# Optimization experiments

Hardware: AMD Instinct MI355X
Metric: run time of the kernel (lower is better)

The kernel has to match this reference:

```python
"""Hybrid conditioned decoder trunk (YOCO-style dual path), DEPTH layers, post-norm DeepNorm.

Layers 0..DEPTH//2-1 (self-decoder): causal multi-scale pooling mixer + squared-ReLU MLP.
After the last pooling layer (including its MLP) one shared set of MLA key/value tensors
(compressed latent -> per-head k_nope / v, plus a single decoupled rotary key) is computed
from the residual stream; every later layer (cross-decoder) runs multi-head latent attention
with its own query path against that one shared K/V, followed by a squared-ReLU MLP.
Every sub-layer: h = x*(1+scale)+shift ; x <- LayerNorm(alpha*x + gate*f(h)), with
(shift, scale, gate) projected from a per-sequence conditioning vector c.

Inputs:  x (BATCH, SEQ, D_MODEL) f32, c (BATCH, D_MODEL) f32, positions (BATCH, SEQ) int32,
         plus parameters (see setup_inputs).
Output:  (BATCH, SEQ, D_MODEL).
"""
import jax, jax.numpy as jnp
from jax import lax

D_MODEL = 1024
BATCH = 16
SEQ = 4096
DEPTH = 4

N_A_LAYERS = DEPTH // 2
N_B_LAYERS = DEPTH - N_A_LAYERS
POOL_WINDOWS = (2, 4, 8, 16)
N_POOL_GROUPS = len(POOL_WINDOWS)
POOL_GROUP_DIM = D_MODEL // N_POOL_GROUPS
QK_NOPE_DIM = 128
QK_ROPE_DIM = 64
V_HEAD_DIM = 128
N_HEADS = D_MODEL // 128
Q_LORA_RANK = D_MODEL // 2
KV_LORA_RANK = D_MODEL // 4
ROPE_THETA = 10000.0
D_FF = 4 * D_MODEL
Q_BLOCK = 128
N_MOD = 6
DEEPNORM_ALPHA = (2.0 * DEPTH) ** 0.25
DEEPNORM_BETA = (8.0 * DEPTH) ** -0.25
LN_EPS = 1e-5
RMS_EPS = 1e-6
MAX_START = 1024
ATTN_SCALE = (QK_NOPE_DIM + QK_ROPE_DIM) ** -0.5


def layer_norm(x, g, b):
    xf = x.astype(jnp.float32)
    mu = jnp.mean(xf, axis=-1, keepdims=True)
    xc = xf - mu
    var = jnp.mean(xc * xc, axis=-1, keepdims=True)
    return (xc * lax.rsqrt(var + LN_EPS) * g + b).astype(x.dtype)


def rms_norm(x, g):
    xf = x.astype(jnp.float32)
    ms = jnp.mean(xf * xf, axis=-1, keepdims=True)
    return (xf * lax.rsqrt(ms + RMS_EPS) * g).astype(x.dtype)


def rope(x, cos, sin):
    x1, x2 = jnp.split(x, 2, axis=-1)
    return jnp.concatenate([x1 * cos - x2 * sin, x2 * cos + x1 * sin], axis=-1)


def modulate(x, shift, scale):
    return x * (1.0 + scale[:, None, :]) + shift[:, None, :]


def causal_multiscale_pool(h):
    b, s, d = h.shape
    hf = h.astype(jnp.float32)
    cs = jnp.cumsum(hf, axis=1)
    t = jnp.arange(s)
    outs = []
    for g, w in enumerate(POOL_WINDOWS):
        csg = cs[..., g * POOL_GROUP_DIM:(g + 1) * POOL_GROUP_DIM]
        shifted = jnp.pad(csg[:, :s - w], ((0, 0), (w, 0), (0, 0)))
        cnt = jnp.minimum(t + 1, w).astype(jnp.float32)[None, :, None]
        outs.append((csg - shifted) / cnt)
    pooled = jnp.concatenate(outs, axis=-1)
    return (pooled - hf).astype(h.dtype)


def pool_mixer(h, w_pool, scale):
    b, s, d = h.shape
    y = causal_multiscale_pool(h).reshape(b, s, N_POOL_GROUPS, POOL_GROUP_DIM)
    y = jnp.einsum('bsgc,gcd->bsgd', y, w_pool).reshape(b, s, d)
    return y * scale


def sq_relu_mlp(h, w1, w2):
    a = jax.nn.relu(h @ w1)
    return (a * a) @ w2


def shared_kv(x, kv_in_w, kv_norm_g, k_up_w, v_up_w, cos, sin):
    b, s, _ = x.shape
    ckr = x @ kv_in_w
    c_kv = rms_norm(ckr[..., :KV_LORA_RANK], kv_norm_g)
    k_rope = rope(ckr[..., KV_LORA_RANK:], cos, sin)
    k_nope = (c_kv @ k_up_w).reshape(b, s, N_HEADS, QK_NOPE_DIM)
    v = (c_kv @ v_up_w).reshape(b, s, N_HEADS, V_HEAD_DIM)
    return k_nope, k_rope, v


def mla_attention(h, q_down_w, q_norm_g, q_up_w, out_w, k_nope, k_rope, v, cos, sin):
    b, s, _ = h.shape
    cq = rms_norm(h @ q_down_w, q_norm_g)
    q = (cq @ q_up_w).reshape(b, s, N_HEADS, QK_NOPE_DIM + QK_ROPE_DIM)
    q_nope = q[..., :QK_NOPE_DIM]
    q_rope = rope(q[..., QK_NOPE_DIM:], cos[:, :, None, :], sin[:, :, None, :])
    nb = s // Q_BLOCK
    qn = q_nope.reshape(b, nb, Q_BLOCK, N_HEADS, QK_NOPE_DIM).transpose(1, 0, 2, 3, 4)
    qr = q_rope.reshape(b, nb, Q_BLOCK, N_HEADS, QK_ROPE_DIM).transpose(1, 0, 2, 3, 4)
    kpos = jnp.arange(s)

    def one_block(args):
        qn_b, qr_b, i = args
        sc = (jnp.einsum('bqhd,bkhd->bhqk', qn_b, k_nope)
              + jnp.einsum('bqhr,bkr->bhqk', qr_b, k_rope)).astype(jnp.float32) * ATTN_SCALE
        qpos = i * Q_BLOCK + jnp.arange(Q_BLOCK)
        mask = kpos[None, :] <= qpos[:, None]
        sc = jnp.where(mask[None, None], sc, -jnp.inf)
        p = jax.nn.softmax(sc, axis=-1).astype(v.dtype)
        return jnp.einsum('bhqk,bkhd->bqhd', p, v)

    o = lax.map(one_block, (qn, qr, jnp.arange(nb)))
    o = o.transpose(1, 0, 2, 3, 4).reshape(b, s, N_HEADS * V_HEAD_DIM)
    return o @ out_w


def setup_inputs(seed: int = 0) -> dict:
    key = jax.random.key(seed)
    ks = jax.random.split(key, 20)
    n = jax.random.normal
    f32 = jnp.float32
    D = D_MODEL
    qk_dim = QK_NOPE_DIM + QK_ROPE_DIM
    start = jax.random.randint(ks[2], (BATCH, 1), 0, MAX_START, dtype=jnp.int32)
    positions = (start + jnp.arange(SEQ, dtype=jnp.int32)[None, :]).astype(jnp.int32)
    return {
        "x": n(ks[0], (BATCH, SEQ, D), f32),
        "c": n(ks[1], (BATCH, D), f32),
        "positions": positions,
        "ada_w": n(ks[3], (DEPTH, D, N_MOD * D), f32) * (0.5 * D ** -0.5),
        "ada_b": 0.01 * n(ks[4], (DEPTH, N_MOD * D), f32),
        "ln_g": 1.0 + 0.02 * n(ks[5], (DEPTH, 2, D), f32),
        "ln_b": 0.02 * n(ks[6], (DEPTH, 2, D), f32),
        "mlp_w1": n(ks[7], (DEPTH, D, D_FF), f32) * D ** -0.5,
        "mlp_w2": n(ks[8], (DEPTH, D_FF, D), f32) * (D_FF ** -0.5 * DEEPNORM_BETA),
        "pool_w": n(ks[9], (N_A_LAYERS, N_POOL_GROUPS, POOL_GROUP_DIM, POOL_GROUP_DIM), f32)
                  * (POOL_GROUP_DIM ** -0.5 * DEEPNORM_BETA),
        "pool_scale": 1.0 + 0.1 * n(ks[10], (N_A_LAYERS, D), f32),
        "q_down_w": n(ks[11], (N_B_LAYERS, D, Q_LORA_RANK), f32) * D ** -0.5,
        "q_norm_g": 1.0 + 0.02 * n(ks[12], (N_B_LAYERS, Q_LORA_RANK), f32),
        "q_up_w": n(ks[13], (N_B_LAYERS, Q_LORA_RANK, N_HEADS * qk_dim), f32) * Q_LORA_RANK ** -0.5,
        "attn_out_w": n(ks[14], (N_B_LAYERS, N_HEADS * V_HEAD_DIM, D), f32)
                      * ((N_HEADS * V_HEAD_DIM) ** -0.5 * DEEPNORM_BETA),
        "kv_in_w": n(ks[15], (D, KV_LORA_RANK + QK_ROPE_DIM), f32) * D ** -0.5,
        "kv_norm_g": 1.0 + 0.02 * n(ks[16], (KV_LORA_RANK,), f32),
        "k_up_w": n(ks[17], (KV_LORA_RANK, N_HEADS * QK_NOPE_DIM), f32) * KV_LORA_RANK ** -0.5,
        "v_up_w": n(ks[18], (KV_LORA_RANK, N_HEADS * V_HEAD_DIM), f32)
                  * (KV_LORA_RANK ** -0.5 * DEEPNORM_BETA),
    }


def reference(x, c, positions, ada_w, ada_b, ln_g, ln_b, mlp_w1, mlp_w2, pool_w, pool_scale,
              q_down_w, q_norm_g, q_up_w, attn_out_w, kv_in_w, kv_norm_g, k_up_w, v_up_w):
    b, s, d = x.shape
    mod = (jnp.einsum('bd,ldm->blm', jax.nn.silu(c), ada_w) + ada_b[None]).reshape(b, DEPTH, N_MOD, d)
    inv_freq = ROPE_THETA ** (-jnp.arange(0, QK_ROPE_DIM, 2, dtype=jnp.float32) / QK_ROPE_DIM)
    ang = positions.astype(jnp.float32)[..., None] * inv_freq
    cos = jnp.cos(ang).astype(x.dtype)
    sin = jnp.sin(ang).astype(x.dtype)

    for l in range(DEPTH):
        shift1, scale1, gate1 = mod[:, l, 0], mod[:, l, 1], mod[:, l, 2]
        shift2, scale2, gate2 = mod[:, l, 3], mod[:, l, 4], mod[:, l, 5]
        h = modulate(x, shift1, scale1)
        if l < N_A_LAYERS:
            y = pool_mixer(h, pool_w[l], pool_scale[l])
        else:
            if l == N_A_LAYERS:
                k_nope, k_rope, v = shared_kv(x, kv_in_w, kv_norm_g, k_up_w, v_up_w, cos, sin)
            j = l - N_A_LAYERS
            y = mla_attention(h, q_down_w[j], q_norm_g[j], q_up_w[j], attn_out_w[j],
                              k_nope, k_rope, v, cos, sin)
        x = layer_norm(DEEPNORM_ALPHA * x + gate1[:, None, :] * y, ln_g[l, 0], ln_b[l, 0])
        h = modulate(x, shift2, scale2)
        y = sq_relu_mlp(h, mlp_w1[l], mlp_w2[l])
        x = layer_norm(DEEPNORM_ALPHA * x + gate2[:, None, :] * y, ln_g[l, 1], ln_b[l, 1])
    return x
```

## Files before the change

### kernel.hip

```cpp
#include <hip/hip_runtime.h>
#include <hip/hip_cooperative_groups.h>
#include <cstdio>
#include <cstdint>
namespace cg = cooperative_groups;

namespace pg8 {
#define PG8_LAS __attribute__((address_space(3)))
typedef unsigned short bf16_t;
typedef short bf16x8 __attribute__((ext_vector_type(8)));
typedef float f32x4 __attribute__((ext_vector_type(4)));
typedef float f32x2 __attribute__((ext_vector_type(2)));
typedef unsigned u32x4 __attribute__((ext_vector_type(4)));
typedef unsigned u32x2 __attribute__((ext_vector_type(2)));
constexpr int BM = 256, BK = 64, HALF = 128, HTB = HALF * BK * 2  , STAGE_BYTES = 8 * HTB, NXCD = 8, WGM = 8;

__host__ __device__ __forceinline__ int lds_byte(int r, int c) { const int st = (r >> 4) * 2 + (c >> 5), rr = r & 15, cc = c & 31, ob = rr * 64 + cc * 2; return st * 1024 + (ob ^ (((ob >> 9) & 1) << 5)); }
__host__ __device__ __forceinline__ void stage_rc(int b, int& R, int& C) { const int st = b / 1024, sb = b % 1024, swz = sb ^ (((sb >> 9) & 1) << 5); R = (st >> 1) * 16 + swz / 64; C = (st & 1) * 32 + (swz % 64) / 2; }
__host__ __device__ __forceinline__ int perm32(int rho) { const int n = rho >> 4, i = rho & 15; return 8 * (i >> 2) + 4 * n + (i & 3); }

struct Unit { int pm, pn; };
struct Gemm { const bf16_t* A; const bf16_t* Bt; int M, N, K, lda; size_t a_pn_off; };

struct StaticOrder {
    int nM, nN, nwg, G, c;
    __host__ __device__ void init(int M, int N, int G_, int c_) { nM = M / BM; nN = N / BM; nwg = nM * nN; G = G_; c = c_; }
    __host__ __device__ bool next(int i, Unit& u) const {
        const long L = (long)i * G + c; if (L >= nwg) return false;
        int wgid = (int)L; { const int q = nwg / NXCD, r = nwg % NXCD, xcd = wgid % NXCD, off = wgid / NXCD; wgid = (xcd < r ? xcd * (q + 1) : r * (q + 1) + (xcd - r) * q) + off; }
        const int nig = WGM * nN, gid = wgid / nig, fm = gid * WGM, gsz = (nM - fm) < WGM ? (nM - fm) : WGM;
        u.pm = fm + ((wgid % nig) % gsz); u.pn = (wgid % nig) / gsz; return true;
    }
    __device__ __forceinline__ void a_ready(const Unit&) const {}
    __device__ __forceinline__ void done(const Unit&) const {}
};

#define EPI_IDS() int t_ = threadIdx.x; asm volatile("" : "+v"(t_)); const int w_ = __builtin_amdgcn_readfirstlane(t_ >> 6), wr = w_ >> 2, wc = w_ & 3, fr = t_ & 15, fq = (t_ & 63) >> 4; (void)wr_; (void)wc_; (void)fr_; (void)fq_
__device__ __forceinline__ unsigned cvt_pk_bf16(float lo, float hi) { unsigned r; asm volatile("v_cvt_pk_bf16_f32 %0, %1, %2" : "=v"(r) : "v"(lo), "v"(hi)); return r; }

template <int ACT> struct EpiBf16 {
    static constexpr bool PERM = true, AFTER_DRAIN = false;
    bf16_t* O; int ldc;
    __device__ __forceinline__ void operator()(const f32x4 (&acc)[2][2][4][2], const Unit& u, int wr_, int wc_, int fr_, int fq_) const {
        EPI_IDS();
        const int row0 = u.pm * BM + wr * 64 + fr; const int col0 = u.pn * BM + wc * 32 + 8 * fq;
#pragma unroll
        for (int ai = 0; ai < 2; ++ai)
#pragma unroll
            for (int m = 0; m < 4; ++m) { bf16_t* rowp = O + (size_t)(row0 + ai * HALF + m * 16) * ldc + col0;
#pragma unroll
                for (int bj = 0; bj < 2; ++bj) { f32x4 v0 = acc[ai][bj][m][0], v1 = acc[ai][bj][m][1];
                    if (ACT == 1) {
#pragma unroll
                        for (int e = 0; e < 4; ++e) { const float a = fmaxf(v0[e], 0.f), b = fmaxf(v1[e], 0.f); v0[e] = a * a; v1[e] = b * b; } }
                    u32x4 w; w.x = cvt_pk_bf16(v0[0], v0[1]); w.y = cvt_pk_bf16(v0[2], v0[3]); w.z = cvt_pk_bf16(v1[0], v1[1]); w.w = cvt_pk_bf16(v1[2], v1[3]);
                    *(u32x4*)(rowp + bj * HALF) = w; } }
    }
};

template <int MODE2> struct EpiHead {
    static constexpr bool PERM = true, AFTER_DRAIN = false;
    bf16_t* O1; bf16_t* O2; const float* rscale; const float* cs;
    __device__ __forceinline__ void operator()(const f32x4 (&acc)[2][2][4][2], const Unit& u, int wr_, int wc_, int fr_, int fq_) const {
        EPI_IDS();
        const int row0 = u.pm * BM + wr * 64 + fr;
#pragma unroll
        for (int ai = 0; ai < 2; ++ai)
#pragma unroll
            for (int m = 0; m < 4; ++m) { const int row = row0 + ai * HALF + m * 16; const float rs = rscale[row];
#pragma unroll
                for (int bj = 0; bj < 2; ++bj) { const f32x4 v0 = acc[ai][bj][m][0] * rs, v1 = acc[ai][bj][m][1] * rs;
                    if (u.pn < 4) {
                        u32x4 w; w.x = cvt_pk_bf16(v0[0], v0[1]); w.y = cvt_pk_bf16(v0[2], v0[3]); w.z = cvt_pk_bf16(v1[0], v1[1]); w.w = cvt_pk_bf16(v1[2], v1[3]);
                        *(u32x4*)(O1 + (size_t)row * 1536 + (u.pn * 2 + bj) * 192 + wc * 32 + 8 * fq) = w;
                    } else if (MODE2 == 0) {
                        u32x4 w; w.x = cvt_pk_bf16(v0[0], v0[1]); w.y = cvt_pk_bf16(v0[2], v0[3]); w.z = cvt_pk_bf16(v1[0], v1[1]); w.w = cvt_pk_bf16(v1[2], v1[3]);
                        *(u32x4*)(O2 + (size_t)row * 1024 + (u.pn - 4) * BM + bj * HALF + wc * 32 + 8 * fq) = w;
                    } else {
                        const int head = (u.pn - 4) * 4 + bj * 2 + (wc >> 1), i0 = ((wc & 1) * 4 + fq) * 4;
                        const f32x4 c0 = *(const f32x4*)(cs + ((size_t)row * 32 + i0) * 2), c1 = *(const f32x4*)(cs + ((size_t)row * 32 + i0) * 2 + 4);
                        const float o10 = v0[0] * c0[0] - v1[0] * c0[1], o20 = v1[0] * c0[0] + v0[0] * c0[1];
                        const float o11 = v0[1] * c0[2] - v1[1] * c0[3], o21 = v1[1] * c0[2] + v0[1] * c0[3];
                        const float o12 = v0[2] * c1[0] - v1[2] * c1[1], o22 = v1[2] * c1[0] + v0[2] * c1[1];
                        const float o13 = v0[3] * c1[2] - v1[3] * c1[3], o23 = v1[3] * c1[2] + v0[3] * c1[3];
                        bf16_t* dst = O1 + (size_t)row * 1536 + head * 192 + 128 + i0;
                        u32x2 w1, w2; w1.x = cvt_pk_bf16(o10, o11); w1.y = cvt_pk_bf16(o12, o13); w2.x = cvt_pk_bf16(o20, o21); w2.y = cvt_pk_bf16(o22, o23);
                        *(u32x2*)dst = w1; *(u32x2*)(dst + 32) = w2;
                    } } }
// ... 277 lines not shown
    const unsigned voff = (unsigned)(sr * VS + sc), koff = (unsigned)(kr * KS + kc), qoff = (unsigned)((wid * QBLK + r32) * QS + hi * 8);
    const int vb0 = (int)(uintptr_t)V_lds + v_rd_base(lane);
    char* qrl = lds + QR_OFF + wid * 4096 + lane * 16;
    const bf16* Kh = cur.K; const bf16* Vh = cur.V;
#define RESC(a) do { if (__any((a) < 1.f)) { if (hi == 0) al_l[r32] = (a); asm volatile("s_waitcnt lgkmcnt(0)" ::: "memory");              \
                     for (int d_ = 0; d_ < 4; ++d_) for (int r = 0; r < 16; ++r) o[d_][r] *= al_l[crow(r, hi)]; } } while (0)
#define KBASE(t) ((t) * KVBLK)
#define MASKT(P0_, P1_, t) do { const int kb_ = KBASE(t); if (kb_ + KVBLK - 1 > qlo) mask_tile(P0_, P1_, qm - kb_, (unsigned)W); } while (0)
    constexpr int NQL = 8;
#define SEAM_K0() do { VMWN(NQL); SWRITE_HK(0); SBAR(); } while (0)
    f32x16 pA0, pA1, pB0, pB1; float mnA, mnB, alA, alB; bf16x8 pa0, pa1, pa2, pa3;
    SWRITE_HV(0); SBAR();
    if (NT > 1) SLOAD_H(Kh, Vh, KBASE(1));
    SBAR(); qkt<0>(pA0, pA1, K_lds, r32, hi, S.qr, qrl);
    MASKT(pA0, pA1, 0); partialSM(pA0, pA1, m_reg, mnA, alA);
    if (NT > 1) { VMW(); SWRITE_H(1); }
    __syncthreads();
#define HALF_STEP(PX0, PX1, mnX, alX, PY0, PY1, alY, t, KB, VB, SB) do {                                                      \
        SBAR(); qkt<KB>(PX0, PX1, K_lds, r32, hi, S.qr, qrl);                                                                       \
        finishSM(PY0, PY1, alY, l_reg, pa0, pa1, pa2, pa3); SBAR();                                                           \
        if ((t) + 1 < NT) { SLOAD_H(Kh, Vh, KBASE((t) + 1)); SBAR(); }                                                        \
        pv_tile<VB>(o, vb0, pa0, pa1, pa2, pa3); MASKT(PX0, PX1, (t)); partialSM(PX0, PX1, m_reg, mnX, alX);                  \
        __syncthreads();                                                                                                      \
        if ((t) + 1 < NT) { VMW(); SWRITE_H(SB); }                                                                            \
        RESC(alX); __syncthreads(); } while (0)
    for (int t = 1; t + 1 < NT; t += 2) {
        HALF_STEP(pB0, pB1, mnB, alB, pA0, pA1, alA, t, 1, 0, 0);
        HALF_STEP(pA0, pA1, mnA, alA, pB0, pB1, alB, t + 1, 0, 1, 1);
    }
    const bool even = (NT & 1) == 0;
    if (even) { SBAR(); qkt<1>(pB0, pB1, K_lds, r32, hi, S.qr, qrl); SBAR(); }
    SLOAD_H(nxt.K, nxt.V, kbn); SBAR();
#pragma unroll
    for (int d0 = 0; d0 < 8; ++d0) S.qr[d0] = ld8(nxt.Q + qoff + d0 * 16);
    SBAR();
    finishSM(pA0, pA1, alA, l_reg, pa0, pa1, pa2, pa3); SBAR();
    pv_tile<0>(o, vb0, pa0, pa1, pa2, pa3);
    if (even) { MASKT(pB0, pB1, NT - 1); partialSM(pB0, pB1, m_reg, mnB, alB); __syncthreads(); RESC(alB);
        finishSM(pB0, pB1, alB, l_reg, pa0, pa1, pa2, pa3); SBAR(); pv_tile<1>(o, vb0, pa0, pa1, pa2, pa3); }
    SBAR(); SEAM_K0();
    const bf16x8 tq0 = ld8(nxt.Q + qoff + 128), tq1 = ld8(nxt.Q + qoff + 144), tq2 = ld8(nxt.Q + qoff + 160), tq3 = ld8(nxt.Q + qoff + 176);
    SBAR();
    if (hi == 0) li_l[r32] = l_reg; asm volatile("s_waitcnt lgkmcnt(0)" ::: "memory");
    float rli[16];
#pragma unroll
    for (int r = 0; r < 16; ++r) rli[r] = __builtin_amdgcn_rcpf(li_l[crow(r, hi)]);
    bf16* Ow = cur.O + (size_t)(wid * QBLK) * OS;
#pragma unroll
    for (int r = 0; r < 16; ++r) { const int orow = crow(r, hi);
#pragma unroll
        for (int d0 = 0; d0 < 4; ++d0) { const float v = o[d0][r] * rli[r];
            const float vn = __builtin_bit_cast(float, __builtin_amdgcn_ds_swizzle(__builtin_bit_cast(int, v), (1 << 10) | 0x1f));
            if ((r32 & 1) == 0) *(unsigned*)(Ow + (size_t)orow * OS + d0 * 32 + r32) = cvtpk(v, vn); } }
    SBAR();
    *(bf16x8*)(qrl) = tq0; *(bf16x8*)(qrl + 1024) = tq1; *(bf16x8*)(qrl + 2048) = tq2; *(bf16x8*)(qrl + 3072) = tq3;
    __syncthreads();
#undef RESC
#undef KBASE
#undef MASKT
#undef SEAM_K0
#undef HALF_STEP
}
#undef KT
#undef VT
#undef VMW
#undef VMWN
#undef SLOAD_H
#undef SWRITE_HK
#undef SWRITE_HV
#undef SWRITE_H
}

namespace mk {
typedef unsigned short bf16;
typedef float f32x4 __attribute__((ext_vector_type(4)));
typedef float f32x2 __attribute__((ext_vector_type(2)));
typedef unsigned u32x4 __attribute__((ext_vector_type(4)));
typedef unsigned u32x2 __attribute__((ext_vector_type(2)));
constexpr int NB = 16, S = 4096, T = NB * S, D = 1024, FF = 4096, NH = 8, QR = 512, KVR = 256, NL = 4;
constexpr float ALPHA = 1.6817928305074290f;
constexpr float LN_EPS = 1e-5f, RMS_EPS = 1e-6f;
constexpr int NTHREADS = 512, NWAVES = 8;
constexpr int LDS_BYTES = 147456;
constexpr size_t MiB = 1u << 20;
constexpr size_t WS_W1T = 0, WS_W2T = 32 * MiB, WS_PWT = 64 * MiB, WS_QDT = 65 * MiB, WS_QUT = 67 * MiB, WS_AOT = 70 * MiB, WS_KVINT = 74 * MiB, WS_KVUT = 75 * MiB;
constexpr size_t WS_MOD = 76 * MiB, WS_ST = 78 * MiB, WS_RQ = 78 * MiB + 512 * 1024, WS_RKV = 78 * MiB + 768 * 1024, WS_CS = 80 * MiB;
constexpr size_t WS_K = 96 * MiB, WS_V = 288 * MiB, WS_H = 416 * MiB, WS_ACT = 544 * MiB, WS_XB = 544 * MiB, WS_Q = 544 * MiB, WS_CKR = 800 * MiB, WS_CQ = 864 * MiB, WS_END = 928 * MiB;
constexpr int HALF_T = T / 2;

struct Params {
    const float* x; const float* c; const int* pos; const float* ada_w; const float* ada_b; const float* ln_g; const float* ln_b; const float* w1; const float* w2;
    const float* pool_w; const float* pool_scale; const float* q_down; const float* q_norm_g; const float* q_up; const float* attn_out; const float* kv_in; const float* kv_norm_g;
    const float* k_up; const float* v_up; float* out; unsigned char* ws;
};

__device__ __forceinline__ unsigned f2bf(float f) { unsigned u = __builtin_bit_cast(unsigned, f); return (u + 0x7fffu + ((u >> 16) & 1u)) >> 16; }
__device__ __forceinline__ unsigned pk2(float lo, float hi) { return f2bf(lo) | (f2bf(hi) << 16); }
__device__ __forceinline__ float bf2f(unsigned short h) { return __builtin_bit_cast(float, (unsigned)h << 16); }
#define SWZ_XOR(v, o) __builtin_bit_cast(float, __builtin_amdgcn_ds_swizzle(__builtin_bit_cast(int, (v)), ((o) << 10) | 0x1f))
__device__ __forceinline__ float wave_sum(float v) {
    v += SWZ_XOR(v, 1); v += SWZ_XOR(v, 2); v += SWZ_XOR(v, 4); v += SWZ_XOR(v, 8); v += SWZ_XOR(v, 16);
    { auto rr = __builtin_amdgcn_permlane32_swap(__float_as_uint(v), __float_as_uint(v), false, false); v = __uint_as_float(rr[0]) + __uint_as_float(rr[1]); }
    return v;
}

__device__ __forceinline__ int map_row(int map, int n) {
    if (map == 0) return n;
    const int h = n / 192, d = n - h * 192;
    if (d < 128) return h * 128 + d;
    const int rd = d - 128, half = rd >> 5, i = rd & 31;
    return 1024 + h * 64 + (i >> 2) * 8 + half * 4 + (i & 3);
}
__device__ __forceinline__ void transpose_item(const float* W, int K, int N, bf16* WT, int row_off, int map, const float* kscale, float* scr, int item, int lane) {
    const int nblk = N / 32, kb = item / nblk, nb = item % nblk, k0 = 64 * kb, n0 = 32 * nb;
#pragma unroll 8
    for (int i = 0; i < 32; ++i) { const int kk = 2 * i + (lane >> 5); float v = W[(size_t)(k0 + kk) * N + n0 + (lane & 31)]; if (kscale) v *= kscale[k0 + kk]; scr[kk * 33 + (lane & 31)] = v; }
    asm volatile("s_waitcnt lgkmcnt(0)" ::: "memory");
    const int c = lane & 7;
#pragma unroll
    for (int j = 0; j < 4; ++j) { const int n = (lane >> 3) + 8 * j; const float* s = scr + (8 * c) * 33 + n;
        u32x4 o; o.x = pk2(s[0 * 33], s[1 * 33]); o.y = pk2(s[2 * 33], s[3 * 33]); o.z = pk2(s[4 * 33], s[5 * 33]); o.w = pk2(s[6 * 33], s[7 * 33]);
        *(u32x4*)(WT + (size_t)(row_off + map_row(map, n0 + n)) * K + k0 + 8 * c) = o; }
    asm volatile("s_waitcnt lgkmcnt(0)" ::: "memory");
}

__device__ __forceinline__ void p0_mod(const Params& p, unsigned char* lds, int tid, int wave, int lane, int bid, int G) {
    float* sc = (float*)lds;
    float* red = sc + 16384;
    float* mod = (float*)(p.ws + WS_MOD);
    for (int i = tid; i < 16384; i += NTHREADS) { const float v = p.c[i]; sc[i] = v / (1.f + __expf(-v)); }
    __syncthreads();
    for (int item = bid; item < 384; item += G) {
        const int gc = item * 64 + lane, l = gc / 6144, m = gc - l * 6144;
        const float* wp = p.ada_w + ((size_t)l * 1024 + wave * 128) * 6144 + m;
        const float* sp = sc + wave * 128;
        float acc[16];
#pragma unroll
        for (int b = 0; b < 16; ++b) acc[b] = 0.f;
#pragma unroll 4
        for (int k = 0; k < 128; ++k) { const float w = wp[(size_t)k * 6144];
#pragma unroll
            for (int b = 0; b < 16; ++b) acc[b] = fmaf(w, sp[b * 1024 + k], acc[b]); }
#pragma unroll
        for (int b = 0; b < 16; ++b) red[(wave * 16 + b) * 64 + lane] = acc[b];
        __syncthreads();
        for (int o = tid; o < 1024; o += NTHREADS) { const int b = o >> 6, ci = o & 63; float s = 0.f;
#pragma unroll
            for (int w = 0; w < 8; ++w) s += red[(w * 16 + b) * 64 + ci];
            const int gcc = item * 64 + ci; mod[(size_t)b * 24576 + gcc] = s + p.ada_b[gcc]; }
        __syncthreads();
    }
}

__device__ __forceinline__ void p0_cs(const Params& p, int gtid, int nthr) {
    float* cs = (float*)(p.ws + WS_CS);
    for (int idx = gtid; idx < T * 32; idx += nthr) {
        const int t = idx >> 5, i = idx & 31;
        double inv = 1.0; for (int j = 0; j < i; ++j) inv *= 0.74989420933245582730;
        const double ang = (double)p.pos[t] * inv;
        const double k = __builtin_rint(ang * 0.63661977236758134308);
        double y = __builtin_fma(-k, 1.57079632673412561417e+00, ang); y = __builtin_fma(-k, 6.07710050650619224932e-11, y);
        const double y2 = y * y;
        double sn = -1.0 / 6227020800.0; sn = sn * y2 + 1.0 / 39916800.0; sn = sn * y2 - 1.0 / 362880.0; sn = sn * y2 + 1.0 / 5040.0; sn = sn * y2 - 1.0 / 120.0; sn = sn * y2 + 1.0 / 6.0; sn = y - y * y2 * sn;
        double cn = 1.0 / 87178291200.0; cn = cn * y2 - 1.0 / 479001600.0; cn = cn * y2 + 1.0 / 3628800.0; cn = cn * y2 - 1.0 / 40320.0; cn = cn * y2 + 1.0 / 720.0; cn = cn * y2 - 1.0 / 24.0; cn = cn * y2 + 0.5; cn = 1.0 - y2 * cn;
        const int q = (int)((long long)k & 3);
        const double cc = (q == 0) ? cn : (q == 1) ? -sn : (q == 2) ? -cn : sn;
        const double ss = (q == 0) ? sn : (q == 1) ? cn : (q == 2) ? -sn : -cn;
        *(f32x2*)(cs + (size_t)idx * 2) = (f32x2){(float)cc, (float)ss};
    }
}

__device__ __forceinline__ void p0_weights(const Params& p, unsigned char* lds, int gw, int NGW, int wave, int lane) {
    float* scr = (float*)(lds + wave * 16384);
    bf16* W1T = (bf16*)(p.ws + WS_W1T); bf16* W2T = (bf16*)(p.ws + WS_W2T); bf16* PWT = (bf16*)(p.ws + WS_PWT); bf16* QDT = (bf16*)(p.ws + WS_QDT);
    bf16* QUT = (bf16*)(p.ws + WS_QUT); bf16* AOT = (bf16*)(p.ws + WS_AOT); bf16* KVINT = (bf16*)(p.ws + WS_KVINT); bf16* KVUT = (bf16*)(p.ws + WS_KVUT);
    constexpr int I_W1 = (D / 64) * (FF / 32), I_W2 = (FF / 64) * (D / 32), I_PW = 4 * 8, I_QD = 16 * 16, I_QU = 8 * 48, I_AO = 16 * 32, I_KVIN = 16 * 10, I_KU = 4 * 32;
    constexpr int NITEMS = 4 * I_W1 + 4 * I_W2 + 8 * I_PW + 2 * I_QD + 2 * I_QU + 2 * I_AO + I_KVIN + 2 * I_KU;
    for (int it = gw; it < NITEMS; it += NGW) {
        int r = it;
        if (r < 4 * I_W1) { const int l = r / I_W1; transpose_item(p.w1 + (size_t)l * D * FF, D, FF, W1T + (size_t)l * D * FF, 0, 0, nullptr, scr, r % I_W1, lane); continue; } r -= 4 * I_W1;
        if (r < 4 * I_W2) { const int l = r / I_W2; transpose_item(p.w2 + (size_t)l * D * FF, FF, D, W2T + (size_t)l * D * FF, 0, 0, nullptr, scr, r % I_W2, lane); continue; } r -= 4 * I_W2;
        if (r < 8 * I_PW) { const int g = r / I_PW; transpose_item(p.pool_w + (size_t)g * 65536, 256, 256, PWT + (size_t)g * 65536, 0, 0, nullptr, scr, r % I_PW, lane); continue; } r -= 8 * I_PW;
        if (r < 2 * I_QD) { const int j = r / I_QD; transpose_item(p.q_down + (size_t)j * D * QR, D, QR, QDT + (size_t)j * D * QR, 0, 0, nullptr, scr, r % I_QD, lane); continue; } r -= 2 * I_QD;
        if (r < 2 * I_QU) { const int j = r / I_QU; transpose_item(p.q_up + (size_t)j * QR * 1536, QR, 1536, QUT + (size_t)j * QR * 1536, 0, 1, p.q_norm_g + j * QR, scr, r % I_QU, lane); continue; } r -= 2 * I_QU;
        if (r < 2 * I_AO) { const int j = r / I_AO; transpose_item(p.attn_out + (size_t)j * D * D, D, D, AOT + (size_t)j * D * D, 0, 0, nullptr, scr, r % I_AO, lane); continue; } r -= 2 * I_AO;
        if (r < I_KVIN) { transpose_item(p.kv_in, D, 320, KVINT, 0, 0, nullptr, scr, r, lane); continue; } r -= I_KVIN;
// ... 28 lines not shown
            h8[64 * j] = (unsigned long long)pk2(h.x, h.y) | ((unsigned long long)pk2(h.z, h.w) << 32); }
    }
}
__device__ __forceinline__ void final_ln(const float* z, const float* lng, const float* lnb, float* out, int gw, int NGW, int lane) {
    for (int m = gw; m < T; m += NGW) {
        const f32x4* xr = (const f32x4*)(z + (size_t)m * D) + lane;
        f32x4 v[4]; float s = 0.f;
#pragma unroll
        for (int j = 0; j < 4; ++j) { v[j] = xr[64 * j]; s += (v[j].x + v[j].y) + (v[j].z + v[j].w); }
        const float mean = wave_sum(s) * (1.f / D); float s2 = 0.f;
#pragma unroll
        for (int j = 0; j < 4; ++j) { v[j] = v[j] - mean; s2 += (v[j].x * v[j].x + v[j].y * v[j].y) + (v[j].z * v[j].z + v[j].w * v[j].w); }
        const float rstd = 1.f / sqrtf(wave_sum(s2) * (1.f / D) + LN_EPS);
        f32x4* o = (f32x4*)(out + (size_t)m * D) + lane;
#pragma unroll
        for (int j = 0; j < 4; ++j) { const int c = 4 * lane + 256 * j; o[64 * j] = v[j] * rstd * *(const f32x4*)(lng + c) + *(const f32x4*)(lnb + c); }
    }
}
__device__ __forceinline__ void rms_rows_q(const bf16* CQ, float* rq, int gw, int NGW, int lane) {
    for (int m = gw; m < T; m += NGW) {
        const u32x4 w = *((const u32x4*)(CQ + (size_t)m * QR) + lane); float ss = 0.f;
#pragma unroll
        for (int e = 0; e < 4; ++e) { const float a = __builtin_bit_cast(float, w[e] << 16), b = __builtin_bit_cast(float, w[e] & 0xffff0000u); ss += a * a + b * b; }
        ss = wave_sum(ss);
        if (lane == 0) rq[m] = 1.f / sqrtf(ss * (1.f / QR) + RMS_EPS);
    }
}
__device__ __forceinline__ void kv_rows(const bf16* CKR, const float* cs, float* rkv, bf16* Kf, int gw, int NGW, int lane) {
    for (int m = gw; m < T; m += NGW) {
        const bf16* row = CKR + (size_t)m * 512;
        const u32x2 w = *((const u32x2*)row + lane); float ss = 0.f;
#pragma unroll
        for (int e = 0; e < 2; ++e) { const float a = __builtin_bit_cast(float, w[e] << 16), b = __builtin_bit_cast(float, w[e] & 0xffff0000u); ss += a * a + b * b; }
        ss = wave_sum(ss);
        if (lane == 0) rkv[m] = 1.f / sqrtf(ss * (1.f / KVR) + RMS_EPS);
        if (lane < 32) { const float k1 = bf2f(row[256 + lane]), k2 = bf2f(row[288 + lane]); const f32x2 c = *(const f32x2*)(cs + ((size_t)m * 32 + lane) * 2);
            const bf16 o1 = (bf16)f2bf(k1 * c.x - k2 * c.y), o2 = (bf16)f2bf(k2 * c.x + k1 * c.y);
            bf16* kd = Kf + (size_t)m * 1536 + 128 + lane;
#pragma unroll
            for (int h = 0; h < 8; ++h) { kd[h * 192] = o1; kd[h * 192 + 32] = o2; } }
    }
}

__device__ __forceinline__ void pool_prep(const float* z, bool raw, const float* lng, const float* lnb, const float* modl, float* st, bf16* P, unsigned char* lds, int tid, int wave, int lane, int bid, int G) {
    f32x2* sst = (f32x2*)lds;
    for (int chunk = bid; chunk < T / 64; chunk += G) {
        const int r0 = chunk * 64, seq0 = r0 & ~(S - 1), b = r0 >> 12;
        const int lo = (r0 - 15 > seq0) ? r0 - 15 : seq0;
        if (!raw) {
            for (int rr = lo + wave; rr < r0 + 64; rr += NWAVES) {
                const f32x4* xr = (const f32x4*)(z + (size_t)rr * D) + lane;
                f32x4 v[4]; float s = 0.f;
#pragma unroll
                for (int j = 0; j < 4; ++j) { v[j] = xr[64 * j]; s += (v[j].x + v[j].y) + (v[j].z + v[j].w); }
                const float mean = wave_sum(s) * (1.f / D); float s2 = 0.f;
#pragma unroll
                for (int j = 0; j < 4; ++j) { v[j] = v[j] - mean; s2 += (v[j].x * v[j].x + v[j].y * v[j].y) + (v[j].z * v[j].z + v[j].w * v[j].w); }
                const float rstd = 1.f / sqrtf(wave_sum(s2) * (1.f / D) + LN_EPS);
                if (lane == 0) { sst[rr - (r0 - 15)] = (f32x2){mean, rstd}; if (rr >= r0) *(f32x2*)(st + (size_t)rr * 2) = (f32x2){mean, rstd}; }
            }
        }
        __syncthreads();
        {
            const int cq = tid & 255, rh = tid >> 8, col = 4 * cq, w = 2 << (cq >> 6), t0 = r0 + rh * 32;
            f32x4 lg = (f32x4){1.f, 1.f, 1.f, 1.f}, lb = (f32x4){0.f, 0.f, 0.f, 0.f};
            if (!raw) { lg = *(const f32x4*)(lng + col); lb = *(const f32x4*)(lnb + col); }
            const f32x4 sh = *(const f32x4*)(modl + (size_t)b * 24576 + col), sc1 = *(const f32x4*)(modl + (size_t)b * 24576 + 1024 + col) + 1.f;
            const int us = (t0 - (w - 1) > seq0) ? t0 - (w - 1) : seq0;
            f32x4 Sx = (f32x4){0.f, 0.f, 0.f, 0.f};
#define HVAL(t_, dst) do { f32x4 zz = *(const f32x4*)(z + (size_t)(t_) * D + col); if (!raw) { const f32x2 s_ = sst[(t_) - (r0 - 15)]; zz = (zz - s_.x) * s_.y * lg + lb; } dst = zz * sc1 + sh; } while (0)
            for (int t = us; t < t0 + 32; ++t) {
                f32x4 hv; HVAL(t, hv); Sx = Sx + hv;
                if (t - w >= us) { f32x4 ho; HVAL(t - w, ho); Sx = Sx - ho; }
                if (t >= t0) { const int n = t - seq0 + 1; const float ic = 1.f / (float)(n < w ? n : w);
                    const f32x4 o = Sx * ic - hv;
                    *(u32x2*)(P + (size_t)t * D + col) = (u32x2){pk2(o.x, o.y), pk2(o.z, o.w)}; }
            }
#undef HVAL
        }
        __syncthreads();
    }
}

__device__ __forceinline__ att::BlockRef att_ref(int L, int pass, const bf16* Q, const bf16* K, const bf16* V, bf16* O) {
    const int bh = L >> 3, x = L & 7, b = bh >> 3, h = bh & 7, qb = pass ? 15 - x : x;
    att::BlockRef r;
    r.Q = Q + ((size_t)b * S + (size_t)qb * 256) * 1536 + h * 192; r.O = O + ((size_t)b * S + (size_t)qb * 256) * 1024 + h * 128;
    r.K = K + (size_t)b * S * 1536 + h * 192; r.V = V + (size_t)b * S * 1024 + h * 128; r.P0 = qb * 256;
    return r;
}
__device__ __forceinline__ void attn_phase(const bf16* Q, const bf16* K, const bf16* V, bf16* O, char* lds, int bid, int G) {
    const int total = NB * NH * 8, stride = G;
    int L = bid; if (L >= total) return;
    int pass = 0;
    att::BlockRef cur = att_ref(L, 0, Q, K, V, O);
    att::Seam Sm;
    att::causal_prime(cur, lds, Sm);
    for (;;) {
        const bool more_pass = pass == 0, more_item = L + stride < total, last = !more_pass && !more_item;
        int passn = pass + 1, Ln = L;
        if (!more_pass) { passn = 0; Ln = more_item ? L + stride : L; }
        const att::BlockRef nxt = last ? cur : att_ref(Ln, passn, Q, K, V, O);
        att::causal_block(cur, nxt, lds, Sm);
        if (last) break;
        cur = nxt; pass = passn; L = Ln;
    }
}

__global__ void __launch_bounds__(NTHREADS, 2) yoco_fwd(Params p_unused) {
    extern __shared__ __attribute__((aligned(16))) unsigned char lds[];
    cg::grid_group grid = cg::this_grid();
#define PH() const __attribute__((address_space(4))) Params* pp_ = (const __attribute__((address_space(4))) Params*)__builtin_amdgcn_kernarg_segment_ptr(); asm volatile("" : "+s"(pp_)); \
             int tid = threadIdx.x; asm volatile("" : "+v"(tid)); int bid = blockIdx.x; asm volatile("" : "+s"(bid)); int G = gridDim.x; asm volatile("" : "+s"(G)); const int lane = tid & 63, wave = __builtin_amdgcn_readfirstlane(tid >> 6), gw = bid * NWAVES + wave, NGW = G * NWAVES; \
             unsigned char* const ws = pp_->ws; float* const Z = pp_->out; (void)lane; (void)gw; (void)NGW; (void)ws; (void)Z; (void)tid
#define WSP(type, off) ((type*)(ws + (off)))
#define LDSL ((PG8_LAS unsigned char*)lds)
#define MODL (WSP(float, WS_MOD) + (size_t)l * 6144)
#define LNG_PREV (pp_->ln_g + (size_t)(l * 2 - 1) * D)
#define LNB_PREV (pp_->ln_b + (size_t)(l * 2 - 1) * D)
#define LNG0 (pp_->ln_g + (size_t)(l * 2) * D)
#define LNB0 (pp_->ln_b + (size_t)(l * 2) * D)

    { PH(); const Params& p = p_unused;
      p0_mod(p, lds, tid, wave, lane, bid, G);
      p0_cs(p, bid * NTHREADS + tid, G * NTHREADS);
      p0_weights(p, lds, gw, NGW, wave, lane); }
    grid.sync();

    for (int l = 0; l < NL; ++l) {
        if (l < 2) {
            { PH(); const bool raw = (l == 0);
              pool_prep(raw ? pp_->x : Z, raw, LNG_PREV, LNB_PREV, MODL, WSP(float, WS_ST), WSP(bf16, WS_H), lds, tid, wave, lane, bid, G); }
            grid.sync();
            { PH(); const bool raw = (l == 0);
              pg8::Gemm g{WSP(bf16, WS_H), WSP(bf16, WS_PWT) + (size_t)l * 4 * 65536, T, D, 256, D, (size_t)512};
              pg8::StaticOrder So; So.init(T, D, G, bid);
              pg8::EpiRes E{raw ? pp_->x : Z, Z, raw ? nullptr : WSP(float, WS_ST), LNG_PREV, LNB_PREV, MODL + 2 * 1024, pp_->pool_scale + (size_t)l * D, 0, ALPHA};
              pg8::gemm_phase<pg8::EpiRes, pg8::StaticOrder, true, true>(LDSL, g, So, E); }
            grid.sync();
        } else {
            const int j = l - 2;
            { PH(); prep_rows(Z, LNG_PREV, LNB_PREV, MODL, 0, WSP(float, WS_ST), WSP(bf16, WS_H), (j == 0) ? WSP(bf16, WS_XB) : nullptr, gw, NGW, lane); }
            grid.sync();
            if (j == 0) { PH();
              pg8::Gemm g{WSP(bf16, WS_XB), WSP(bf16, WS_KVINT), T, 512, D, D, (size_t)0};
              pg8::StaticOrder So; So.init(T, 512, G, bid);
              pg8::EpiBf16<0> E{WSP(bf16, WS_CKR), 512};
              pg8::gemm_phase<pg8::EpiBf16<0>, pg8::StaticOrder, true, true>(LDSL, g, So, E); }
            { PH();
              pg8::Gemm g{WSP(bf16, WS_H), WSP(bf16, WS_QDT) + (size_t)j * D * QR, T, QR, D, D, (size_t)0};
              pg8::StaticOrder So; So.init(T, QR, G, bid);
              pg8::EpiBf16<0> E{WSP(bf16, WS_CQ), QR};
              pg8::gemm_phase<pg8::EpiBf16<0>, pg8::StaticOrder, true, true>(LDSL, g, So, E); }
            grid.sync();
            { PH(); if (j == 0) kv_rows(WSP(bf16, WS_CKR), WSP(float, WS_CS), WSP(float, WS_RKV), WSP(bf16, WS_K), gw, NGW, lane);
              rms_rows_q(WSP(bf16, WS_CQ), WSP(float, WS_RQ), gw, NGW, lane); }
            grid.sync();
            if (j == 0) { PH();
              pg8::Gemm g{WSP(bf16, WS_CKR), WSP(bf16, WS_KVUT), T, 2048, KVR, 512, (size_t)0};
              pg8::StaticOrder So; So.init(T, 2048, G, bid);
              pg8::EpiHead<0> E{WSP(bf16, WS_K), WSP(bf16, WS_V), WSP(float, WS_RKV), WSP(float, WS_CS)};
              pg8::gemm_phase<pg8::EpiHead<0>, pg8::StaticOrder, true, true>(LDSL, g, So, E); }
            { PH();
              pg8::Gemm g{WSP(bf16, WS_CQ), WSP(bf16, WS_QUT) + (size_t)j * QR * 1536, T, 1536, QR, QR, (size_t)0};
              pg8::StaticOrder So; So.init(T, 1536, G, bid);
              pg8::EpiHead<1> E{WSP(bf16, WS_Q), nullptr, WSP(float, WS_RQ), WSP(float, WS_CS)};
              pg8::gemm_phase<pg8::EpiHead<1>, pg8::StaticOrder, true, true>(LDSL, g, So, E); }
            grid.sync();
#ifndef NO_ATT
            { PH(); attn_phase(WSP(bf16, WS_Q), WSP(bf16, WS_K), WSP(bf16, WS_V), WSP(bf16, WS_H), (char*)lds, bid, G); }
#endif
            grid.sync();
            { PH();
              pg8::Gemm g{WSP(bf16, WS_H), WSP(bf16, WS_AOT) + (size_t)j * D * D, T, D, D, D, (size_t)0};
              pg8::StaticOrder So; So.init(T, D, G, bid);
              pg8::EpiRes E{Z, Z, WSP(float, WS_ST), LNG_PREV, LNB_PREV, MODL + 2 * 1024, nullptr, 0, ALPHA};
              pg8::gemm_phase<pg8::EpiRes, pg8::StaticOrder, true, true>(LDSL, g, So, E); }
            grid.sync();
        }
        { PH(); prep_rows(Z, LNG0, LNB0, MODL, 3, WSP(float, WS_ST), WSP(bf16, WS_H), nullptr, gw, NGW, lane); }
        grid.sync();
        for (int half = 0; half < 2; ++half) {
            { PH();
              pg8::Gemm g{WSP(bf16, WS_H) + (size_t)half * HALF_T * D, WSP(bf16, WS_W1T) + (size_t)l * D * FF, HALF_T, FF, D, D, (size_t)0};
              pg8::StaticOrder So; So.init(HALF_T, FF, G, bid);
              pg8::EpiBf16<1> E{WSP(bf16, WS_ACT), FF};
              pg8::gemm_phase<pg8::EpiBf16<1>, pg8::StaticOrder, true, true>(LDSL, g, So, E); }
            grid.sync();
            { PH();
              pg8::Gemm g{WSP(bf16, WS_ACT), WSP(bf16, WS_W2T) + (size_t)l * D * FF, HALF_T, D, FF, FF, (size_t)0};
              pg8::StaticOrder So; So.init(HALF_T, D, G, bid);
              pg8::EpiRes E{Z, Z, WSP(float, WS_ST), LNG0, LNB0, MODL + 5 * 1024, nullptr, half * HALF_T, ALPHA};
              pg8::gemm_phase<pg8::EpiRes, pg8::StaticOrder, true, true>(LDSL, g, So, E); }
            grid.sync();
        }
    }
    { PH(); final_ln(Z, pp_->ln_g + (size_t)7 * D, pp_->ln_b + (size_t)7 * D, Z, gw, NGW, lane); }
}
}

extern "C" void kernel_launch(void* const* d_in, const int* in_sizes, int n_in, void* d_out, int out_size, void* d_ws, size_t ws_size, hipStream_t stream) {
    using namespace mk;
    static int grid = 0;
    if (grid == 0) {
        if (n_in != 19 || in_sizes[0] != T * D || out_size != T * D || ws_size < WS_END) { fprintf(stderr, "kernel_launch: unexpected shapes (n_in %d, in0 %d, out %d, ws %zu)\n", n_in, n_in > 0 ? in_sizes[0] : -1, out_size, ws_size); grid = -1; return; }
        int dev = 0, cus = 0, per_cu = 0;
        (void)hipGetDevice(&dev); (void)hipDeviceGetAttribute(&cus, hipDeviceAttributeMultiprocessorCount, dev);
        if (hipFuncSetAttribute((const void*)yoco_fwd, hipFuncAttributeMaxDynamicSharedMemorySize, LDS_BYTES) != hipSuccess) { fprintf(stderr, "kernel_launch: hipFuncSetAttribute failed\n"); grid = -1; return; }
        if (hipOccupancyMaxActiveBlocksPerMultiprocessor(&per_cu, (const void*)yoco_fwd, NTHREADS, LDS_BYTES) != hipSuccess || per_cu < 1) { fprintf(stderr, "kernel_launch: occupancy query gave %d\n", per_cu); per_cu = 1; }
        (void)hipGetLastError();
        grid = cus * per_cu;
    }
    if (grid < 0) return;
    Params p{};
    p.x = (const float*)d_in[0]; p.c = (const float*)d_in[1]; p.pos = (const int*)d_in[2]; p.ada_w = (const float*)d_in[3]; p.ada_b = (const float*)d_in[4];
    p.ln_g = (const float*)d_in[5]; p.ln_b = (const float*)d_in[6]; p.w1 = (const float*)d_in[7]; p.w2 = (const float*)d_in[8]; p.pool_w = (const float*)d_in[9];
    p.pool_scale = (const float*)d_in[10]; p.q_down = (const float*)d_in[11]; p.q_norm_g = (const float*)d_in[12]; p.q_up = (const float*)d_in[13]; p.attn_out = (const float*)d_in[14];
    p.kv_in = (const float*)d_in[15]; p.kv_norm_g = (const float*)d_in[16]; p.k_up = (const float*)d_in[17]; p.v_up = (const float*)d_in[18];
    p.out = (float*)d_out; p.ws = (unsigned char*)d_ws;
    void* args[] = {&p};
    const hipError_t e = hipLaunchCooperativeKernel((const void*)yoco_fwd, dim3(grid), dim3(NTHREADS), args, LDS_BYTES, stream);
    if (e != hipSuccess) fprintf(stderr, "kernel_launch: cooperative launch failed: %s (grid %d)\n", hipGetErrorString(e), grid);
}
```

Before: 9.646 ms.

## Replace grid.sync with hierarchical per-XCD atomic barrier and remap attention items

Replaces cooperative-groups grid.sync with a two-level barrier: blocks first arrive on a per-XCD counter, then one leader per XCD arrives on a top-level counter, with counts discovered at startup and cached in LDS. The goal is to cut the cost of the many grid-wide syncs between phases. It also remaps attention work items so that, with a 256-block grid, items sharing a batch and head land on the same XCD for L2 locality. It adds a control region in the workspace that is memset before each launch, plus spin timeouts, and it includes DUP_* macros (off by default) for timing experiments.

```diff
diff --git a/kernel.hip b/kernel.hip
--- a/kernel.hip
+++ b/kernel.hip
@@ -3,6 +3,21 @@
 #include <cstdio>
 #include <cstdint>
 namespace cg = cooperative_groups;
+#ifndef DUP_G1
+#define DUP_G1 0
+#endif
+#ifndef DUP_ATT
+#define DUP_ATT 0
+#endif
+#ifndef DUP_ROWS
+#define DUP_ROWS 0
+#endif
+#ifndef DUP_SYNC
+#define DUP_SYNC 0
+#endif
+#ifndef DUP_G2
+#define DUP_G2 0
+#endif
 
 namespace pg8 {
 #define PG8_LAS __attribute__((address_space(3)))
@@ -446,10 +461,11 @@
 constexpr float LN_EPS = 1e-5f, RMS_EPS = 1e-6f;
 constexpr int NTHREADS = 512, NWAVES = 8;
 constexpr int LDS_BYTES = 147456;
+constexpr int MISC_OFF = 131072 + 4096;
 constexpr size_t MiB = 1u << 20;
 constexpr size_t WS_W1T = 0, WS_W2T = 32 * MiB, WS_PWT = 64 * MiB, WS_QDT = 65 * MiB, WS_QUT = 67 * MiB, WS_AOT = 70 * MiB, WS_KVINT = 74 * MiB, WS_KVUT = 75 * MiB;
 constexpr size_t WS_MOD = 76 * MiB, WS_ST = 78 * MiB, WS_RQ = 78 * MiB + 512 * 1024, WS_RKV = 78 * MiB + 768 * 1024, WS_CS = 80 * MiB;
-constexpr size_t WS_K = 96 * MiB, WS_V = 288 * MiB, WS_H = 416 * MiB, WS_ACT = 544 * MiB, WS_XB = 544 * MiB, WS_Q = 544 * MiB, WS_CKR = 800 * MiB, WS_CQ = 864 * MiB, WS_END = 928 * MiB;
+constexpr size_t WS_K = 96 * MiB, WS_V = 288 * MiB, WS_H = 416 * MiB, WS_ACT = 544 * MiB, WS_XB = 544 * MiB, WS_Q = 544 * MiB, WS_CKR = 800 * MiB, WS_CQ = 864 * MiB, WS_CTL = 928 * MiB, CTL_BYTES = 65536, WS_END = 929 * MiB;
 constexpr int HALF_T = T / 2;
 
 struct Params {
@@ -466,6 +482,75 @@
     v += SWZ_XOR(v, 1); v += SWZ_XOR(v, 2); v += SWZ_XOR(v, 4); v += SWZ_XOR(v, 8); v += SWZ_XOR(v, 16);
     { auto rr = __builtin_amdgcn_permlane32_swap(__float_as_uint(v), __float_as_uint(v), false, false); v = __uint_as_float(rr[0]) + __uint_as_float(rr[1]); }
     return v;
+}
+
+#define LAS __attribute__((address_space(3)))
+#define XB_TMO      128
+#define XB_XCNT(j)  (256  + 64 * (j))
+#define XB_XSUB(j)  (1280 + 64 * (j))
+#define XB_XGEN(j)  (2304 + 64 * (j))
+#define XB_TOP      3328
+#define XB_TOPGEN   3392
+#define XCD_BAR_WORDS 3456
+#define XB_SPIN_CAP (1u << 18)
+
+__device__ __forceinline__ unsigned xb_ld(unsigned* p)              { return __hip_atomic_load(p, __ATOMIC_RELAXED, __HIP_MEMORY_SCOPE_AGENT); }
+__device__ __forceinline__ unsigned xb_add(unsigned* p, unsigned v) { return __hip_atomic_fetch_add(p, v, __ATOMIC_RELAXED, __HIP_MEMORY_SCOPE_AGENT); }
+__device__ __forceinline__ unsigned xb_xcc_id() { return (unsigned)__builtin_amdgcn_s_getreg((3 << 11) | 20) & 0xFu; }
+#define XB_SPIN(cond, bar) do { unsigned _sp = 0; while (cond) { __builtin_amdgcn_s_sleep(1); \
+    if ((++_sp & 255u) == 0u) { if (xb_ld(&(bar)[XB_TMO])) break; if (_sp > XB_SPIN_CAP) { atomicAdd(&(bar)[XB_TMO], 1u); break; } } } } while (0)
+
+struct XcdBarrier {
+    unsigned* bar; unsigned x;
+    volatile LAS unsigned* st;
+};
+
+__device__ __forceinline__ XcdBarrier xcd_barrier_post(unsigned* bar, volatile LAS unsigned* st) {
+    XcdBarrier b; b.bar = bar; b.x = xb_xcc_id(); b.st = st;
+    if (threadIdx.x == 0) (void)xb_add(&bar[XB_XCNT(b.x)], 1u);
+    return b;
+}
+__device__ __forceinline__ void xcd_barrier_complete(unsigned* bar, unsigned x, unsigned& nloc, unsigned& nx) {
+    const unsigned G = gridDim.x * gridDim.y * gridDim.z;
+    unsigned sum, cnt, mine, sp = 0u;
+    for (;;) {
+        sum = 0u; cnt = 0u; mine = 0u;
+#pragma unroll
+        for (unsigned j = 0; j < 16; ++j) { const unsigned c = xb_ld(&bar[XB_XCNT(j)]); sum += c; cnt += (c > 0u) ? 1u : 0u; mine = (j == x) ? c : mine; }
+        if (sum == G) break;
+        __builtin_amdgcn_s_sleep(1);
+        if ((++sp & 255u) == 0u) { if (xb_ld(&bar[XB_TMO])) break; if (sp > XB_SPIN_CAP) { atomicAdd(&bar[XB_TMO], 1u); break; } }
+    }
+    nloc = mine > 0u ? mine : 1u; nx = cnt > 0u ? cnt : 1u;
+}
+
+__device__ __forceinline__ void xcd_barrier(const XcdBarrier& b) {
+    asm volatile("s_waitcnt vmcnt(0)" ::: "memory");
+    __syncthreads();
+    if (threadIdx.x == 0) {
+        unsigned* bar = b.bar;
+        __builtin_amdgcn_s_waitcnt(0);
+        unsigned nloc = b.st[0], nx = b.st[1];
+        if (nloc == 0u) { xcd_barrier_complete(bar, b.x, nloc, nx); b.st[0] = nloc; b.st[1] = nx; }
+        const unsigned old = xb_add(&bar[XB_XSUB(b.x)], 1u);
+        const unsigned gen = old / nloc;
+        if (old + 1u == (gen + 1u) * nloc) {
+            __builtin_amdgcn_fence(__ATOMIC_RELEASE, "agent");
+            asm volatile("s_waitcnt vmcnt(0)" ::: "memory");
+            const unsigned og = xb_add(&bar[XB_TOP], 1u);
+            const unsigned tg = og / nx;
+            if (og + 1u == (tg + 1u) * nx) xb_add(&bar[XB_TOPGEN], 1u);
+            else XB_SPIN(xb_ld(&bar[XB_TOPGEN]) == tg, bar);
+            __builtin_amdgcn_fence(__ATOMIC_ACQUIRE, "agent");
+            xb_add(&bar[XB_XGEN(b.x)], 1u);
+            asm volatile("s_waitcnt vmcnt(0)" ::: "memory");
+        } else {
+            XB_SPIN(xb_ld(&bar[XB_XGEN(b.x)]) == gen, bar);
+            __builtin_amdgcn_fence(__ATOMIC_ACQUIRE, "agent");
+            asm volatile("s_waitcnt vmcnt(0)" ::: "memory");
+        }
+    }
+    __syncthreads();
 }
 
 __device__ __forceinline__ int map_row(int map, int n) {
@@ -660,6 +745,11 @@
     }
 }
 
+__device__ __forceinline__ int att_item(int L, int G) {
+    if (G != 256) return L;
+    const int i = L >> 8, w = L & 255, xcd = w & 7, k = w >> 3, idx = i * 32 + k;
+    return (((idx >> 3) * 8 + xcd) << 3) + (idx & 7);
+}
 __device__ __forceinline__ att::BlockRef att_ref(int L, int pass, const bf16* Q, const bf16* K, const bf16* V, bf16* O) {
     const int bh = L >> 3, x = L & 7, b = bh >> 3, h = bh & 7, qb = pass ? 15 - x : x;
     att::BlockRef r;
@@ -671,14 +761,14 @@
     const int total = NB * NH * 8, stride = G;
     int L = bid; if (L >= total) return;
     int pass = 0;
-    att::BlockRef cur = att_ref(L, 0, Q, K, V, O);
+    att::BlockRef cur = att_ref(att_item(L, G), 0, Q, K, V, O);
     att::Seam Sm;
     att::causal_prime(cur, lds, Sm);
     for (;;) {
         const bool more_pass = pass == 0, more_item = L + stride < total, last = !more_pass && !more_item;
         int passn = pass + 1, Ln = L;
         if (!more_pass) { passn = 0; Ln = more_item ? L + stride : L; }
-        const att::BlockRef nxt = last ? cur : att_ref(Ln, passn, Q, K, V, O);
+        const att::BlockRef nxt = last ? cur : att_ref(att_item(Ln, G), passn, Q, K, V, O);
         att::causal_block(cur, nxt, lds, Sm);
         if (last) break;
         cur = nxt; pass = passn; L = Ln;
@@ -692,6 +782,9 @@
              int tid = threadIdx.x; asm volatile("" : "+v"(tid)); int bid = blockIdx.x; asm volatile("" : "+s"(bid)); int G = gridDim.x; asm volatile("" : "+s"(G)); const int lane = tid & 63, wave = __builtin_amdgcn_readfirstlane(tid >> 6), gw = bid * NWAVES + wave, NGW = G * NWAVES; \
              unsigned char* const ws = pp_->ws; float* const Z = pp_->out; (void)lane; (void)gw; (void)NGW; (void)ws; (void)Z; (void)tid
 #define WSP(type, off) ((type*)(ws + (off)))
+#define XSYNC1() do { const __attribute__((address_space(4))) Params* pq_ = (const __attribute__((address_space(4))) Params*)__builtin_amdgcn_kernarg_segment_ptr(); asm volatile("" : "+s"(pq_)); \
+        XcdBarrier b_; b_.bar = (unsigned*)(pq_->ws + WS_CTL); b_.x = xb_xcc_id(); b_.st = (volatile LAS unsigned*)((LAS unsigned char*)lds + MISC_OFF); xcd_barrier(b_); } while (0)
+#define GSYNC() do { XSYNC1(); if (DUP_SYNC) XSYNC1(); } while (0)
 #define LDSL ((PG8_LAS unsigned char*)lds)
 #define MODL (WSP(float, WS_MOD) + (size_t)l * 6144)
 #define LNG_PREV (pp_->ln_g + (size_t)(l * 2 - 1) * D)
@@ -699,6 +792,8 @@
 #define LNG0 (pp_->ln_g + (size_t)(l * 2) * D)
 #define LNB0 (pp_->ln_b + (size_t)(l * 2) * D)
 
+    { volatile LAS unsigned* misc = (volatile LAS unsigned*)((LAS unsigned char*)lds + MISC_OFF); if (threadIdx.x < 32) misc[threadIdx.x] = 0u; __syncthreads();
+      (void)xcd_barrier_post((unsigned*)(p_unused.ws + WS_CTL), misc); }
     { PH(); const Params& p = p_unused;
       p0_mod(p, lds, tid, wave, lane, bid, G);
       p0_cs(p, bid * NTHREADS + tid, G * NTHREADS);
@@ -709,17 +804,17 @@
         if (l < 2) {
             { PH(); const bool raw = (l == 0);
               pool_prep(raw ? pp_->x : Z, raw, LNG_PREV, LNB_PREV, MODL, WSP(float, WS_ST), WSP(bf16, WS_H), lds, tid, wave, lane, bid, G); }
-            grid.sync();
+            GSYNC();
             { PH(); const bool raw = (l == 0);
               pg8::Gemm g{WSP(bf16, WS_H), WSP(bf16, WS_PWT) + (size_t)l * 4 * 65536, T, D, 256, D, (size_t)512};
               pg8::StaticOrder So; So.init(T, D, G, bid);
               pg8::EpiRes E{raw ? pp_->x : Z, Z, raw ? nullptr : WSP(float, WS_ST), LNG_PREV, LNB_PREV, MODL + 2 * 1024, pp_->pool_scale + (size_t)l * D, 0, ALPHA};
               pg8::gemm_phase<pg8::EpiRes, pg8::StaticOrder, true, true>(LDSL, g, So, E); }
-            grid.sync();
+            GSYNC();
         } else {
             const int j = l - 2;
             { PH(); prep_rows(Z, LNG_PREV, LNB_PREV, MODL, 0, WSP(float, WS_ST), WSP(bf16, WS_H), (j == 0) ? WSP(bf16, WS_XB) : nullptr, gw, NGW, lane); }
-            grid.sync();
+            GSYNC();
             if (j == 0) { PH();
               pg8::Gemm g{WSP(bf16, WS_XB), WSP(bf16, WS_KVINT), T, 512, D, D, (size_t)0};
               pg8::StaticOrder So; So.init(T, 512, G, bid);
@@ -730,10 +825,10 @@
               pg8::StaticOrder So; So.init(T, QR, G, bid);
               pg8::EpiBf16<0> E{WSP(bf16, WS_CQ), QR};
               pg8::gemm_phase<pg8::EpiBf16<0>, pg8::StaticOrder, true, true>(LDSL, g, So, E); }
-            grid.sync();
+            GSYNC();
             { PH(); if (j == 0) kv_rows(WSP(bf16, WS_CKR), WSP(float, WS_CS), WSP(float, WS_RKV), WSP(bf16, WS_K), gw, NGW, lane);
               rms_rows_q(WSP(bf16, WS_CQ), WSP(float, WS_RQ), gw, NGW, lane); }
-            grid.sync();
+            GSYNC();
             if (j == 0) { PH();
               pg8::Gemm g{WSP(bf16, WS_CKR), WSP(bf16, WS_KVUT), T, 2048, KVR, 512, (size_t)0};
               pg8::StaticOrder So; So.init(T, 2048, G, bid);
@@ -744,33 +839,36 @@
               pg8::StaticOrder So; So.init(T, 1536, G, bid);
               pg8::EpiHead<1> E{WSP(bf16, WS_Q), nullptr, WSP(float, WS_RQ), WSP(float, WS_CS)};
               pg8::gemm_phase<pg8::EpiHead<1>, pg8::StaticOrder, true, true>(LDSL, g, So, E); }
-            grid.sync();
+            GSYNC();
 #ifndef NO_ATT
-            { PH(); attn_phase(WSP(bf16, WS_Q), WSP(bf16, WS_K), WSP(bf16, WS_V), WSP(bf16, WS_H), (char*)lds, bid, G); }
+            for (int rep = 0; rep < 1 + DUP_ATT; ++rep) { PH(); attn_phase(WSP(bf16, WS_Q), WSP(bf16, WS_K), WSP(bf16, WS_V), WSP(bf16, WS_H), (char*)lds, bid, G); }
 #endif
-            grid.sync();
+            GSYNC();
             { PH();
               pg8::Gemm g{WSP(bf16, WS_H), WSP(bf16, WS_AOT) + (size_t)j * D * D, T, D, D, D, (size_t)0};
               pg8::StaticOrder So; So.init(T, D, G, bid);
               pg8::EpiRes E{Z, Z, WSP(float, WS_ST), LNG_PREV, LNB_PREV, MODL + 2 * 1024, nullptr, 0, ALPHA};
               pg8::gemm_phase<pg8::EpiRes, pg8::StaticOrder, true, true>(LDSL, g, So, E); }
-            grid.sync();
+            GSYNC();
         }
-        { PH(); prep_rows(Z, LNG0, LNB0, MODL, 3, WSP(float, WS_ST), WSP(bf16, WS_H), nullptr, gw, NGW, lane); }
-        grid.sync();
+        for (int rep = 0; rep < 1 + DUP_ROWS; ++rep) { PH(); prep_rows(Z, LNG0, LNB0, MODL, 3, WSP(float, WS_ST), WSP(bf16, WS_H), nullptr, gw, NGW, lane); }
+        GSYNC();
         for (int half = 0; half < 2; ++half) {
             { PH();
               pg8::Gemm g{WSP(bf16, WS_H) + (size_t)half * HALF_T * D, WSP(bf16, WS_W1T) + (size_t)l * D * FF, HALF_T, FF, D, D, (size_t)0};
               pg8::StaticOrder So; So.init(HALF_T, FF, G, bid);
               pg8::EpiBf16<1> E{WSP(bf16, WS_ACT), FF};
+              for (int rep = 0; rep < 1 + DUP_G1; ++rep)
               pg8::gemm_phase<pg8::EpiBf16<1>, pg8::StaticOrder, true, true>(LDSL, g, So, E); }
-            grid.sync();
+            GSYNC();
             { PH();
               pg8::Gemm g{WSP(bf16, WS_ACT), WSP(bf16, WS_W2T) + (size_t)l * D * FF, HALF_T, D, FF, FF, (size_t)0};
               pg8::StaticOrder So; So.init(HALF_T, D, G, bid);
+              if (DUP_G2 && l < 2) { pg8::EpiRes E2{Z, WSP(float, WS_K), WSP(float, WS_ST), LNG0, LNB0, MODL + 5 * 1024, nullptr, half * HALF_T, ALPHA};
+                  pg8::gemm_phase<pg8::EpiRes, pg8::StaticOrder, true, true>(LDSL, g, So, E2); }
               pg8::EpiRes E{Z, Z, WSP(float, WS_ST), LNG0, LNB0, MODL + 5 * 1024, nullptr, half * HALF_T, ALPHA};
               pg8::gemm_phase<pg8::EpiRes, pg8::StaticOrder, true, true>(LDSL, g, So, E); }
-            grid.sync();
+            GSYNC();
         }
     }
     { PH(); final_ln(Z, pp_->ln_g + (size_t)7 * D, pp_->ln_b + (size_t)7 * D, Z, gw, NGW, lane); }
@@ -796,6 +894,7 @@
     p.pool_scale = (const float*)d_in[10]; p.q_down = (const float*)d_in[11]; p.q_norm_g = (const float*)d_in[12]; p.q_up = (const float*)d_in[13]; p.attn_out = (const float*)d_in[14];
     p.kv_in = (const float*)d_in[15]; p.kv_norm_g = (const float*)d_in[16]; p.k_up = (const float*)d_in[17]; p.v_up = (const float*)d_in[18];
     p.out = (float*)d_out; p.ws = (unsigned char*)d_ws;
+    if (hipMemsetAsync((char*)d_ws + WS_CTL, 0, CTL_BYTES, stream) != hipSuccess) { fprintf(stderr, "kernel_launch: hipMemsetAsync failed\n"); return; }
     void* args[] = {&p};
     const hipError_t e = hipLaunchCooperativeKernel((const void*)yoco_fwd, dim3(grid), dim3(NTHREADS), args, LDS_BYTES, stream);
     if (e != hipSuccess) fprintf(stderr, "kernel_launch: cooperative launch failed: %s (grid %d)\n", hipGetErrorString(e), grid);
```

Measured after the change: 9.099 ms. 5.7% less time.
